# Performance work log

Hardware: AMD Instinct MI355X
Metric: run time of the kernel (lower is better)

Reference implementation:

```python
"""Two-layer interleaved hybrid trunk for a chunk-causal streaming encoder.

Layer i uses token mixer (i mod 2): 0 -> differential attention (Diff-Transformer),
1 -> DSA sparse attention (lightning indexer + top-k gathered keys). Every layer is
pre-RMSNorm token mixer + residual, then pre-RMSNorm squared-ReLU MLP + residual.
All softmax mixers use QK-norm and partial rotary (first quarter of each head dim,
theta=500000). Mixing is chunk-causal with chunks of 64 frames.

Inputs:  x (BATCH, SEQ, D_MODEL) float32, positions (BATCH, SEQ) int32, parameters
         stacked per mixer type (leading dim = number of layers using that mixer).
Output:  (BATCH, SEQ, D_MODEL)
"""
import math
import jax, jax.numpy as jnp
from jax import lax

D_MODEL = 1024
BATCH = 2
SEQ = 8192
DEPTH = 2

CHUNK = 64
Q_BLOCK = 128
ROPE_THETA = 500000.0
ROPE_FRACTION = 4
NORM_EPS = 1e-6
N_MIXERS = 2
DIFF_HEAD_DIM = 64
DIFF_HEADS = D_MODEL // (2 * DIFF_HEAD_DIM)
DIFF_V_DIM = 2 * DIFF_HEAD_DIM
DSA_HEAD_DIM = 64
DSA_HEADS = D_MODEL // DSA_HEAD_DIM
DSA_Q_RANK = D_MODEL // 4
IDX_HEADS = 8
IDX_DIM = 64
TOPK_MAX = 256
D_FF = 4 * D_MODEL

N_DIFF_LAYERS = (DEPTH + 1) // 2
N_DSA_LAYERS = DEPTH // 2


def rms_norm(x, g=None):
    xf = x.astype(jnp.float32)
    y = xf * lax.rsqrt(jnp.mean(xf * xf, axis=-1, keepdims=True) + NORM_EPS)
    if g is not None:
        y = y * g.astype(jnp.float32)
    return y.astype(x.dtype)


def rope_tables(positions, head_dim):
    rot = head_dim // ROPE_FRACTION
    inv = ROPE_THETA ** (-jnp.arange(0, rot, 2, dtype=jnp.float32) / rot)
    ang = positions.astype(jnp.float32)[..., None] * inv
    return jnp.cos(ang)[:, :, None, :], jnp.sin(ang)[:, :, None, :]


def apply_partial_rope(x, cos, sin):
    half = cos.shape[-1]
    rot = 2 * half
    x1 = x[..., :half].astype(jnp.float32)
    x2 = x[..., half:rot].astype(jnp.float32)
    r = jnp.concatenate([x1 * cos - x2 * sin, x2 * cos + x1 * sin], axis=-1).astype(x.dtype)
    return jnp.concatenate([r, x[..., rot:]], axis=-1)


def diff_attention(h, w_in, q_g, k_g, lam_q1, lam_k1, lam_q2, lam_k2, subln_g, w_out,
                   cos, sin, lam_init):
    B, S, _ = h.shape
    H, d = DIFF_HEADS, DIFF_HEAD_DIM
    proj = h @ w_in
    q, k, v = jnp.split(proj, [2 * H * d, 4 * H * d], axis=-1)
    q = apply_partial_rope(rms_norm(q.reshape(B, S, 2 * H, d), q_g), cos, sin) * (d ** -0.5)
    k = apply_partial_rope(rms_norm(k.reshape(B, S, 2 * H, d), k_g), cos, sin)
    q = q.reshape(B, S, H, 2, d)
    k = k.reshape(B, S, H, 2, d)
    v = v.reshape(B, S, H, DIFF_V_DIM)
    lam = (jnp.exp(jnp.sum(lam_q1.astype(jnp.float32) * lam_k1.astype(jnp.float32)))
           - jnp.exp(jnp.sum(lam_q2.astype(jnp.float32) * lam_k2.astype(jnp.float32)))
           + lam_init)
    n_blocks = S // Q_BLOCK
    key_chunk = jnp.arange(S) // CHUNK
    q_blocks = q.reshape(B, n_blocks, Q_BLOCK, H, 2, d).swapaxes(0, 1)

    def block(args):
        qb, start = args
        q_chunk = (start + jnp.arange(Q_BLOCK)) // CHUNK
        mask = key_chunk[None, :] <= q_chunk[:, None]
        s = jnp.einsum('bqhcd,bkhcd->bhcqk', qb, k).astype(jnp.float32)
        p = jax.nn.softmax(jnp.where(mask, s, -jnp.inf), axis=-1)
        a = p[:, :, 0] - lam * p[:, :, 1]
        return jnp.einsum('bhqk,bkhe->bqhe', a.astype(v.dtype), v)

    o = lax.map(block, (q_blocks, jnp.arange(n_blocks) * Q_BLOCK))
    o = o.swapaxes(0, 1).reshape(B, S, H, DIFF_V_DIM)
    o = rms_norm(o, subln_g) * (1.0 - lam_init)
    return o.reshape(B, S, H * DIFF_V_DIM) @ w_out


def dsa_attention(h, w_in, cq_g, w_uq, w_uq_idx, q_g, k_g, w_out, cos, sin):
    B, S, _ = h.shape
    H, d, R, HI, DI = DSA_HEADS, DSA_HEAD_DIM, DSA_Q_RANK, IDX_HEADS, IDX_DIM
    proj = h @ w_in
    c_q, k, v, k_idx, w_idx = jnp.split(
        proj, [R, R + H * d, R + 2 * H * d, R + 2 * H * d + DI], axis=-1)
    c_q = rms_norm(c_q, cq_g)
    q = (c_q @ w_uq).reshape(B, S, H, d)
    q_idx = apply_partial_rope((c_q @ w_uq_idx).reshape(B, S, HI, DI), cos, sin)
    k_idx = apply_partial_rope(rms_norm(k_idx)[:, :, None, :], cos, sin)[:, :, 0]
    w_idx = w_idx * ((HI ** -0.5) * (DI ** -0.5))
    q = apply_partial_rope(rms_norm(q, q_g), cos, sin) * (d ** -0.5)
    k = apply_partial_rope(rms_norm(k.reshape(B, S, H, d), k_g), cos, sin)
    v = v.reshape(B, S, H, d)
    topk = min(TOPK_MAX, S // 4)
    n_blocks = S // Q_BLOCK
    key_chunk = jnp.arange(S) // CHUNK
    qb_all = q.reshape(B, n_blocks, Q_BLOCK, H, d).swapaxes(0, 1)
    qib_all = q_idx.reshape(B, n_blocks, Q_BLOCK, HI, DI).swapaxes(0, 1)
    wb_all = w_idx.reshape(B, n_blocks, Q_BLOCK, HI).swapaxes(0, 1)
    gather = jax.vmap(lambda arr, ids: arr[ids])

    def block(args):
        qb, qib, wb, start = args
        q_chunk = (start + jnp.arange(Q_BLOCK)) // CHUNK
        mask = key_chunk[None, :] <= q_chunk[:, None]
        dots = jnp.einsum('bqhe,bke->bqhk', qib, k_idx).astype(jnp.float32)
        score = jnp.einsum('bqh,bqhk->bqk', wb.astype(jnp.float32), jax.nn.relu(dots))
        score = jnp.where(mask, score, -jnp.inf)
        vals, idx = lax.top_k(score, topk)
        valid = jnp.isfinite(vals)
        kg = gather(k, idx)
        vg = gather(v, idx)
        s = jnp.einsum('bqhd,bqkhd->bhqk', qb, kg).astype(jnp.float32)
        p = jax.nn.softmax(jnp.where(valid[:, None], s, -jnp.inf), axis=-1)
        return jnp.einsum('bhqk,bqkhd->bqhd', p.astype(vg.dtype), vg)

    o = lax.map(block, (qb_all, qib_all, wb_all, jnp.arange(n_blocks) * Q_BLOCK))
    o = o.swapaxes(0, 1).reshape(B, S, H * d)
    return o @ w_out


def sq_relu_mlp(h, w1, w2):
    u = jax.nn.relu(h @ w1)
    return (u * u) @ w2


def setup_inputs(seed: int = 0) -> dict:
    key = jax.random.key(seed)
    ks = iter(jax.random.split(key, 32))
    D = D_MODEL

    def nrm(shape, scale):
        return jax.random.normal(next(ks), shape, jnp.float32) * scale

    def gain(shape):
        return 1.0 + nrm(shape, 0.02)

    nA, nB = N_DIFF_LAYERS, N_DSA_LAYERS
    dsa_in = DSA_Q_RANK + 2 * DSA_HEADS * DSA_HEAD_DIM + IDX_DIM + IDX_HEADS
    x = nrm((BATCH, SEQ, D), 1.0)
    offset = jax.random.randint(next(ks), (BATCH, 1), 0, 4096, dtype=jnp.int32)
    positions = (offset + jnp.arange(SEQ, dtype=jnp.int32)[None, :]).astype(jnp.int32)
    return {
        "x": x,
        "positions": positions,
        "norm_mix": gain((DEPTH, D)),
        "norm_mlp": gain((DEPTH, D)),
        "mlp_w1": nrm((DEPTH, D, D_FF), D ** -0.5),
        "mlp_w2": nrm((DEPTH, D_FF, D), D_FF ** -0.5),
        "diff_w_in": nrm((nA, D, 6 * DIFF_HEADS * DIFF_HEAD_DIM), D ** -0.5),
        "diff_q_norm": gain((nA, DIFF_HEAD_DIM)),
        "diff_k_norm": gain((nA, DIFF_HEAD_DIM)),
        "diff_lam_q1": nrm((nA, DIFF_HEAD_DIM), 0.1),
        "diff_lam_k1": nrm((nA, DIFF_HEAD_DIM), 0.1),
        "diff_lam_q2": nrm((nA, DIFF_HEAD_DIM), 0.1),
        "diff_lam_k2": nrm((nA, DIFF_HEAD_DIM), 0.1),
        "diff_subln": gain((nA, DIFF_V_DIM)),
        "diff_w_out": nrm((nA, DIFF_HEADS * DIFF_V_DIM, D), (DIFF_HEADS * DIFF_V_DIM) ** -0.5),
        "dsa_w_in": nrm((nB, D, dsa_in), D ** -0.5),
        "dsa_cq_norm": gain((nB, DSA_Q_RANK)),
        "dsa_w_uq": nrm((nB, DSA_Q_RANK, DSA_HEADS * DSA_HEAD_DIM), DSA_Q_RANK ** -0.5),
        "dsa_w_uq_idx": nrm((nB, DSA_Q_RANK, IDX_HEADS * IDX_DIM), DSA_Q_RANK ** -0.5),
        "dsa_q_norm": gain((nB, DSA_HEAD_DIM)),
        "dsa_k_norm": gain((nB, DSA_HEAD_DIM)),
        "dsa_w_out": nrm((nB, DSA_HEADS * DSA_HEAD_DIM, D), (DSA_HEADS * DSA_HEAD_DIM) ** -0.5),
    }


def reference(x, positions, norm_mix, norm_mlp, mlp_w1, mlp_w2,
              diff_w_in, diff_q_norm, diff_k_norm, diff_lam_q1, diff_lam_k1,
              diff_lam_q2, diff_lam_k2, diff_subln, diff_w_out,
              dsa_w_in, dsa_cq_norm, dsa_w_uq, dsa_w_uq_idx, dsa_q_norm, dsa_k_norm,
              dsa_w_out):
    cos, sin = rope_tables(positions, DIFF_HEAD_DIM)
    for i in range(DEPTH):
        h = rms_norm(x, norm_mix[i])
        j = i // N_MIXERS
        if i % N_MIXERS == 0:
            lam_init = 0.8 - 0.6 * math.exp(-0.3 * i)
            mix = diff_attention(h, diff_w_in[j], diff_q_norm[j], diff_k_norm[j],
                                 diff_lam_q1[j], diff_lam_k1[j], diff_lam_q2[j],
                                 diff_lam_k2[j], diff_subln[j], diff_w_out[j],
                                 cos, sin, lam_init)
        else:
            mix = dsa_attention(h, dsa_w_in[j], dsa_cq_norm[j], dsa_w_uq[j],
                                dsa_w_uq_idx[j], dsa_q_norm[j], dsa_k_norm[j],
                                dsa_w_out[j], cos, sin)
        x = x + mix
        x = x + sq_relu_mlp(rms_norm(x, norm_mlp[i]), mlp_w1[i], mlp_w2[i])
    return x
```

## Files before the change

### kernel.hip

```cpp
#include <hip/hip_runtime.h>
#include <stdint.h>
#include <math.h>
#include <stdio.h>
#ifndef PROBE_PHASE
#define PROBE_PHASE (-1)
#endif
#define LAS __attribute__((address_space(3)))
#define GAS __attribute__((address_space(1)))
typedef unsigned short bf16_t;
typedef short bf16x8 __attribute__((ext_vector_type(8)));
typedef float f32x4 __attribute__((ext_vector_type(4)));
typedef float f32x16 __attribute__((ext_vector_type(16)));
typedef unsigned u32x4 __attribute__((ext_vector_type(4)));
typedef unsigned u32x2 __attribute__((ext_vector_type(2)));

constexpr int BATCH = 2, SEQ = 8192, DM = 1024, DFF = 4096, TOK = BATCH * SEQ;
constexpr float EPS = 1e-6f;
constexpr float LOG2E = 1.4426950408889634f;
constexpr int NIN1 = 2376, NIN1P = 2560;
constexpr size_t MiB = 1u << 20;
constexpr size_t WS_XB = 0, WS_Q = 32 * MiB, WS_K = 64 * MiB, WS_V = 96 * MiB, WS_U = 32 * MiB;
constexpr size_t WS_CQ = 160 * MiB, WS_QI = 168 * MiB, WS_KI = 184 * MiB, WS_MASK = 186 * MiB;
constexpr size_t WS_CS = 204 * MiB, WS_MISC = 205 * MiB, WS_PART = 206 * MiB, WS_CQP = 207 * MiB, WS_WIDX = 207 * MiB + 256 * 1024;
constexpr size_t WS_QIN = WS_MISC + 512 * 1024;
// ... 688 lines not shown
template <int VAR = 0> __device__ __forceinline__ void attn1_unit(LAS unsigned char* lds, const int wave, int b, int h, int qb, const bf16_t* Q, const bf16_t* __restrict__ K, const bf16_t* __restrict__ V, bf16_t* O,
                                           const unsigned long long* __restrict__ MASK, bool dry) {
    const int lane = fresh_lane(), r32 = lane & 31, hi = lane >> 5;
    const size_t rowbase = (size_t)b * SEQ;
    const int q0 = qb * 256 + wave * 32;
    const int NT = 4 * qb + 4;
    const int mylast = 4 * qb + (wave >> 1);
    const int krow = 8 * wave + (lane >> 3);
    const bf16_t* ksrc = K + (rowbase + krow) * DM + h * 64 + att_k_src_chunk(krow, lane & 7) * 8;
    const bf16_t* vsrc = V + (rowbase + krow) * DM + h * 64 + ((lane & 7) ^ (((krow >> 1) & 1) << 2)) * 8;
    const unsigned ldsb = (unsigned)(unsigned long long)lds;
    const unsigned long long* mrow = MASK + (size_t)b * 128 * SEQ + q0;
#define A1_ISSUE(t, st) do { const unsigned sb_ = (unsigned)__builtin_amdgcn_readfirstlane(ldsb + (st) * A1_STAGE); const size_t go_ = (size_t)(t) * 64 * DM; \
        glds16(ksrc + go_, sb_ + wave * 1024); glds16(vsrc + go_, sb_ + 8192 + wave * 1024); \
        glds4((const unsigned*)(mrow + (size_t)(t) * SEQ) + lane, (unsigned)__builtin_amdgcn_readfirstlane(ldsb + A1_MASK + ((st) * NWAVES + wave) * 256)); } while (0)
    bf16x8 qr[4];
    { const bf16_t* Qw = Q + (rowbase + q0) * DM + h * 64;
#pragma unroll
      for (int d0 = 0; d0 < 4; ++d0) qr[d0] = *(const bf16x8*)(Qw + (size_t)r32 * DM + d0 * 16 + hi * 8); }
    A1_ISSUE(0, 0); A1_ISSUE(1, 1);
    f32x16 o[2]; o[0] = (f32x16){}; o[1] = (f32x16){};
    f32x16 ol = (f32x16){};
    float l = 0.f;
    int koff[4], vboff[2];
    { const int sw = (r32 >> 1) & 7, q4 = (lane & 15) >> 2, vbase = (4 * hi + q4) * 128 + ((lane >> 4) & 1) * 32 + (lane & 3) * 8;
#pragma unroll
      for (int d = 0; d < 4; ++d) koff[d] = r32 * 128 + (((2 * d + hi) ^ sw) << 4);
#pragma unroll
      for (int d = 0; d < 2; ++d) vboff[d] = vbase + ((d ^ ((q4 >> 1) & 1)) << 6); }
    bf16x8 pa[4]; pa[0] = (bf16x8){}; pa[1] = (bf16x8){}; pa[2] = (bf16x8){}; pa[3] = (bf16x8){};
    int sk = 0, sv = 3;
    if (wave >= 4) __builtin_amdgcn_s_setprio(1);
    for (int t = 0; t <= NT; ++t) {
        if (VAR & 32) { asm volatile("s_waitcnt vmcnt(0) lgkmcnt(0)" ::: "memory"); } else
        if (t + 1 < NT) ATT_WAIT_BAR_N(3); else ATT_WAIT_BAR();
        if (!(VAR & 64)) if (t + 2 < NT) A1_ISSUE(t + 2, ((sk + 2) & 3));
        const unsigned long long mw = *(const LAS unsigned long long*)(lds + A1_MASK + (sk * NWAVES + wave) * 256 + r32 * 8);
        const unsigned mlo = (unsigned)mw >> (4 * hi), mhi = (unsigned)(mw >> 32) >> (4 * hi);
        if (t <= mylast + 1) {
            const LAS unsigned char* Kslot = lds + sk * A1_STAGE;
            const LAS unsigned char* Vslot = lds + (t == 0 ? 0 : sv) * A1_STAGE + 8192;
            att_step<2, true, VAR>(o, ol, pa, l, Kslot, Vslot, koff, vboff, qr, mlo, mhi, t <= mylast);
        }
        sv = sk; sk = (sk + 1) & 3;
    }
#undef A1_ISSUE
    __builtin_amdgcn_s_setprio(0);
    if (dry) asm volatile("" :: "v"(o[0]), "v"(o[1]), "v"(ol));
    if (!dry)
#pragma unroll
    for (int r = 0; r < 16; ++r) {
        const float rl = 1.0f / ol[r];
        bf16_t* op = O + (rowbase + q0 + crow(r, hi)) * DM + h * 64 + r32;
        op[0] = (bf16_t)(cvt_pk_bf16(o[0][r] * rl, 0.f) & 0xffffu); op[32] = (bf16_t)(cvt_pk_bf16(o[1][r] * rl, 0.f) & 0xffffu);
    }
    (void)l;
    ATT_WAIT_BAR();
}
__device__ __forceinline__ void attn1_phase(LAS unsigned char* lds, const int wave, unsigned char* ws, bool dry) {
    const int G = gridDim.x, bx = blockIdx.x;
    const bf16_t* Q = (const bf16_t*)(ws + WS_Q); const bf16_t* K = (const bf16_t*)(ws + WS_K); const bf16_t* V = (const bf16_t*)(ws + WS_V);
    for (int vb = bx; vb < 256; vb += G) {
        const int x = vb & 7, j = vb >> 3;
#pragma unroll 1
        for (int i = 0; i < 4; ++i) {
            const int jj = (j + 16 * (i >> 1)) & 31, qb = (i & 1) ? 31 - jj : jj, bh = 4 * x + i;
#if defined(PROBE_ATT1_VAR)
            if (dry) attn1_unit<PROBE_ATT1_VAR>(lds, wave, bh >> 4, bh & 15, qb, Q, K, V, (bf16_t*)(ws + WS_Q), (const unsigned long long*)(ws + WS_MASK), dry); else
#endif
            attn1_unit<0>(lds, wave, bh >> 4, bh & 15, qb, Q, K, V, (bf16_t*)(ws + WS_Q), (const unsigned long long*)(ws + WS_MASK), dry);
        }
    }
}
constexpr int IX_NB = 512, IX_HSTR = 513, IX_CAP = 320, IX_BSTR = 257;
constexpr int IX_HIST = 0, IX_CK = 0, IX_CI = 32 * IX_CAP * 4, IX_BM = 66560, IX_META = IX_BM + 32 * IX_BSTR * 4 + 128;
static_assert(IX_CI + 32 * IX_CAP * 2 <= IX_BM && 32 * IX_HSTR * 4 <= IX_BM && IX_META + 512 <= RING_BYTES, "indexer LDS map");

__device__ __forceinline__ void ix_abs_fma(f32x16& sc, const f32x16& d, float ah) {
#pragma unroll
    for (int r = 0; r < 16; ++r) { float t = sc[r]; asm("v_fma_f32 %0, %1, |%2|, %0" : "+v"(t) : "v"(ah), "v"(d[r])); sc[r] = t; }
}
__device__ __forceinline__ void ix_scores(f32x16& sc, const bf16x8 (&kf)[4], const bf16x8 (&qf)[8][4], const bf16x8 (&qc)[4], const float (&ah)[8]) {
    sc = (f32x16){};
#pragma unroll
    for (int s = 0; s < 4; ++s) sc = __builtin_amdgcn_mfma_f32_32x32x16_bf16(kf[s], qc[s], sc, 0, 0, 0);
    f32x16 d0 = (f32x16){}, d1;
#pragma unroll
    for (int s = 0; s < 4; ++s) d0 = __builtin_amdgcn_mfma_f32_32x32x16_bf16(kf[s], qf[0][s], d0, 0, 0, 0);
    asm volatile("" : "+v"(sc), "+v"(d0));
    __builtin_amdgcn_sched_barrier(0);
#pragma unroll
    for (int h = 0; h < 8; h += 2) {
        d1 = (f32x16){};
#pragma unroll
        for (int s = 0; s < 4; ++s) d1 = __builtin_amdgcn_mfma_f32_32x32x16_bf16(kf[s], qf[h + 1][s], d1, 0, 0, 0);
        asm volatile("" : "+v"(d1), "+v"(d0), "+v"(sc));
        __builtin_amdgcn_sched_barrier(0);
        ix_abs_fma(sc, d0, ah[h]);
        asm volatile("" : "+v"(sc));
        __builtin_amdgcn_sched_barrier(0);
        if (h + 2 < 8) {
            d0 = (f32x16){};
#pragma unroll
            for (int s = 0; s < 4; ++s) d0 = __builtin_amdgcn_mfma_f32_32x32x16_bf16(kf[s], qf[h + 2][s], d0, 0, 0, 0);
            asm volatile("" : "+v"(d0), "+v"(d1), "+v"(sc));
        } else {
            asm volatile("s_nop 15\n\ts_nop 3" : "+v"(d1), "+v"(sc));
        }
        __builtin_amdgcn_sched_barrier(0);
        ix_abs_fma(sc, d1, ah[h + 1]);
        asm volatile("" : "+v"(sc));
        __builtin_amdgcn_sched_barrier(0);
    }
}
__device__ __forceinline__ void ix_combine(bf16x8 (&qc)[4], const bf16x8 (&qf)[8][4], const float (&ah)[8]) {
#pragma unroll
    for (int s = 0; s < 4; ++s) {
        float acc[8];
#pragma unroll
        for (int j = 0; j < 8; ++j) acc[j] = 0.f;
#pragma unroll
        for (int h = 0; h < 8; ++h)
#pragma unroll
            for (int j = 0; j < 8; ++j) acc[j] = __builtin_fmaf(ah[h], __uint_as_float((unsigned)(unsigned short)qf[h][s][j] << 16), acc[j]);
        u32x4 w; w.x = cvt_pk_bf16(acc[0], acc[1]); w.y = cvt_pk_bf16(acc[2], acc[3]); w.z = cvt_pk_bf16(acc[4], acc[5]); w.w = cvt_pk_bf16(acc[6], acc[7]);
        qc[s] = __builtin_bit_cast(bf16x8, w);
    }
}
__device__ __forceinline__ int ix_bin(float sc, float Rs, float scale) {
    const int b = (int)__builtin_fmaf(sc, scale, Rs);
    return b < 0 ? 0 : (b > IX_NB - 1 ? IX_NB - 1 : b);
}
__device__ __forceinline__ void ix_loadk(bf16x8 (&kf)[4], const bf16_t* KIb, int kt, int r32, int hi) {
    const bf16_t* p = KIb + (size_t)(kt * 32 + r32) * 64 + hi * 8;
#pragma unroll
    for (int s = 0; s < 4; ++s) kf[s] = *(const bf16x8*)(p + s * 16);
}

__device__ __forceinline__ void idx_unit(LAS unsigned char* lds, const int wave, unsigned char* ws, int b, int qt, const int dry) {
    const int lane = fresh_lane(), r32 = lane & 31, hi = lane >> 5, tid = wave * 64 + lane;
    const int chunk = qt >> 1;
    const size_t tok0 = (size_t)b * SEQ + (size_t)qt * 32;
    unsigned* MASK32 = (unsigned*)(ws + WS_MASK);
    if (chunk < 4) {
        if (!dry) for (int t = wave; t <= chunk; t += 8) MASK32[((size_t)(b * 128 + t) * SEQ + qt * 32 + r32) * 2 + hi] = 0xFFFFFFFFu;
        return;
    }
    const bf16_t* KIb = (const bf16_t*)(ws + WS_KI) + (size_t)b * SEQ * 64;
    LAS unsigned* HIST = (LAS unsigned*)(lds + IX_HIST);
    LAS float* CK = (LAS float*)(lds + IX_CK);
    LAS unsigned short* CI = (LAS unsigned short*)(lds + IX_CI);
    LAS unsigned* BM = (LAS unsigned*)(lds + IX_BM);
    LAS int* META = (LAS int*)(lds + IX_META);
#define IX_LOADQ(qf) do { const bf16_t* qp_ = (const bf16_t*)(ws + WS_QI) + (tok0 + r32) * 512 + hi * 8; \
        _Pragma("unroll") for (int h = 0; h < 8; ++h) _Pragma("unroll") for (int s = 0; s < 4; ++s) qf[h][s] = *(const bf16x8*)(qp_ + h * 64 + s * 16); } while (0)
    float a[8]; float R;
    { const float* np = (const float*)(ws + WS_QIN) + (tok0 + r32) * 8;
      const f32x4 n0 = *(const f32x4*)np, n1 = *(const f32x4*)(np + 4);
#pragma unroll
      for (int h = 0; h < 4; ++h) { a[h] = 0.5f * n0[h]; a[4 + h] = 0.5f * n1[h]; }
      R = (((fabsf(n0[0]) + fabsf(n0[1])) + (fabsf(n0[2]) + fabsf(n0[3]))) + ((fabsf(n1[0]) + fabsf(n1[1])) + (fabsf(n1[2]) + fabsf(n1[3])))) * 1.03f;
      R = fmaxf(R, 1e-30f); }
    const float scale = (float)(IX_NB / 2) / R, Rs = (float)(IX_NB / 2);
    const int nkt = 2 * (chunk + 1);
    for (int i = tid; i < 32 * IX_HSTR; i += NWAVES * 64) HIST[i] = 0u;
    for (int i = tid; i < 32 * IX_BSTR; i += NWAVES * 64) BM[i] = 0u;
    if (tid < 128) META[tid] = 0;
    LDS_WAIT(); __builtin_amdgcn_s_barrier(); asm volatile("" ::: "memory");
    {
        bf16x8 qf[8][4]; IX_LOADQ(qf);
        bf16x8 qc[4]; ix_combine(qc, qf, a);
        bf16x8 kf[4], kn[4];
        if (wave < nkt) ix_loadk(kf, KIb, wave, r32, hi);
#pragma unroll 1
        for (int kt = wave; kt < nkt; kt += 8) {
            if (kt + 8 < nkt) ix_loadk(kn, KIb, kt + 8, r32, hi);
            f32x16 sc;
            ix_scores(sc, kf, qf, qc, a);
#pragma unroll
            for (int r = 0; r < 16; ++r) {
                const int bin = ix_bin(sc[r], Rs, scale);
                __hip_atomic_fetch_add(HIST + r32 * IX_HSTR + bin, 1u, __ATOMIC_RELAXED, __HIP_MEMORY_SCOPE_WORKGROUP);
            }
#pragma unroll
            for (int s = 0; s < 4; ++s) kf[s] = kn[s];
        }
    }
    LDS_WAIT(); __builtin_amdgcn_s_barrier(); asm volatile("" ::: "memory");
#pragma unroll 1
    for (int i = 0; i < 4; ++i) {
        const int q = wave * 4 + i;
        int lane8 = 8 * lane; asm volatile("" : "+v"(lane8));
        unsigned wv[8]; unsigned c = 0;
#pragma unroll
        for (int w = 0; w < 8; ++w) { wv[w] = HIST[q * IX_HSTR + lane8 + w]; c += wv[w]; }
        unsigned x = c;
#pragma unroll
        for (int off = 1; off < 64; off <<= 1) { const unsigned y = __shfl_down(x, off); if (lane + off < 64) x += y; }
        const unsigned sx = x - c;
        if (sx < 256u && x >= 256u) {
            unsigned cum = sx; int found = 0, tb = 0, kr = 0, tc = 0;
#pragma unroll
            for (int w = 7; w >= 0; --w) {
                if (!found) { if (cum + wv[w] >= 256u) { found = 1; tb = lane8 + w; kr = 256 - (int)cum; tc = (int)wv[w]; } else cum += wv[w]; }
            }
            META[q] = tb; META[32 + q] = kr; META[64 + q] = tc;
        }
    }
    LDS_WAIT(); __builtin_amdgcn_s_barrier(); asm volatile("" ::: "memory");
    if (dry == 1) return;
    {
        const int tb = META[r32];
        bf16x8 qf[8][4]; IX_LOADQ(qf);
        bf16x8 qc[4]; ix_combine(qc, qf, a);
        bf16x8 kf[4], kn[4];
        if (wave < nkt) ix_loadk(kf, KIb, wave, r32, hi);
#pragma unroll 1
        for (int kt = wave; kt < nkt; kt += 8) {
            if (kt + 8 < nkt) ix_loadk(kn, KIb, kt + 8, r32, hi);
            f32x16 sc;
            ix_scores(sc, kf, qf, qc, a);
            unsigned bits = 0u;
#pragma unroll
            for (int r = 0; r < 16; ++r) {
                const int bin = ix_bin(sc[r], Rs, scale);
                const int pos = (r & 3) + 8 * (r >> 2);
                if (bin > tb) bits |= 1u << pos;
                if (bin == tb) {
                    const int p = __hip_atomic_fetch_add(META + 96 + r32, 1, __ATOMIC_RELAXED, __HIP_MEMORY_SCOPE_WORKGROUP);
                    if (p < IX_CAP) { CK[r32 * IX_CAP + p] = sc[r]; CI[r32 * IX_CAP + p] = (unsigned short)(kt * 32 + pos + 4 * hi); }
                }
            }
            bits <<= 4 * hi;
            bits |= __shfl_xor(bits, 32);
            if (hi == 0) BM[r32 * IX_BSTR + kt] = bits;
#pragma unroll
            for (int s = 0; s < 4; ++s) kf[s] = kn[s];
        }
    }
    LDS_WAIT(); __builtin_amdgcn_s_barrier(); asm volatile("" ::: "memory");
    if (dry == 2) return;
#pragma unroll 1
    for (int i = 0; i < 4; ++i) {
        const int q = wave * 4 + i;
        int c = META[96 + q]; c = c > IX_CAP ? IX_CAP : c;
        const int kr = META[32 + q];
        unsigned key[5]; int idx[5]; bool val[5];
#pragma unroll
        for (int sl = 0; sl < 5; ++sl) {
            const int e = lane + 64 * sl; val[sl] = e < c;
            const unsigned u = val[sl] ? __float_as_uint(CK[q * IX_CAP + e]) : 0u;
            key[sl] = (u & 0x80000000u) ? ~u : (u | 0x80000000u);
            idx[sl] = val[sl] ? (int)CI[q * IX_CAP + e] : 0x7fffffff;
        }
        unsigned prefix = 0u;
#pragma unroll 1
        for (int bit = 31; bit >= 0; --bit) {
            const unsigned trial = prefix | (1u << bit); int cnt = 0;
#pragma unroll
            for (int sl = 0; sl < 5; ++sl) cnt += __popcll(__ballot(val[sl] && key[sl] >= trial));
            if (cnt >= kr) prefix = trial;
        }
        int cgt = 0, ceq = 0;
#pragma unroll
        for (int sl = 0; sl < 5; ++sl) { cgt += __popcll(__ballot(val[sl] && key[sl] > prefix)); ceq += __popcll(__ballot(val[sl] && key[sl] == prefix)); }
        const int need = kr - cgt;
        int ithr = 0x7fffffff;
        if (need < ceq) {
            int pre = 0;
#pragma unroll 1
            for (int bit = 12; bit >= 0; --bit) {
                const int trial = pre | (1 << bit); int cnt = 0;
#pragma unroll
                for (int sl = 0; sl < 5; ++sl) cnt += __popcll(__ballot(val[sl] && key[sl] == prefix && idx[sl] < trial));
                if (cnt < need) pre = trial;
            }
            ithr = pre;
        }
#pragma unroll
        for (int sl = 0; sl < 5; ++sl)
            if (val[sl] && (key[sl] > prefix || (key[sl] == prefix && idx[sl] <= ithr)))
                __hip_atomic_fetch_or(BM + q * IX_BSTR + (idx[sl] >> 5), 1u << (idx[sl] & 31), __ATOMIC_RELAXED, __HIP_MEMORY_SCOPE_WORKGROUP);
    }
    LDS_WAIT(); __builtin_amdgcn_s_barrier(); asm volatile("" ::: "memory");
#undef IX_LOADQ
    if (dry) return;
    for (int t = wave; t <= chunk; t += 8) MASK32[((size_t)(b * 128 + t) * SEQ + qt * 32 + r32) * 2 + hi] = BM[r32 * IX_BSTR + 2 * t + hi];
    LDS_WAIT(); __builtin_amdgcn_s_barrier(); asm volatile("" ::: "memory");
}
__device__ __forceinline__ void idx_phase(LAS unsigned char* lds, const int wave, unsigned char* ws) {
    for (int v = blockIdx.x; v < 256; v += gridDim.x) {
        const int b = v >> 7, j = v & 127;
#pragma unroll 1
        for (int u = 0; u < 2; ++u) idx_unit(lds, wave, ws, b, u ? 255 - j : j, 0);
#if defined(PROBE_IDX_DRY)
#pragma unroll 1
        for (int u = 0; u < 4; ++u) idx_unit(lds, wave, ws, b, (u & 1) ? 255 - j : j, PROBE_IDX_DRY);
#endif
    }
}
struct Args { const float* in[22]; float* out; unsigned char* ws; int ph_lo, ph_hi, coop, pad; };
enum Phase { P_PRO = 0, P_IN0, P_ATT0, P_OUT0, P_UP0, P_DN0, P_IN1, P_QUP, P_IDX, P_ATT1, P_OUT1, P_UP1, P_DN1, P_N, P_BRIDGE = 20 };

template <class Epi> __device__ __forceinline__ void run_gemm(LAS unsigned char* lds, const int wave, const bf16_t* A, const bf16_t* Bt, int N, int K, const Epi& E) {
    pg8::Gemm g{A, Bt, TOK, N, K}; pg8::StaticOrder S; S.init(TOK, N, (int)gridDim.x, (int)blockIdx.x);
    pg8::gemm_phase<Epi, pg8::StaticOrder, true, true>(lds, g, S, E, wave, fresh_lane());
}

__global__ void __launch_bounds__(NWAVES * 64, 2) mk_fwd(Args args) {
    extern __shared__ __attribute__((aligned(16))) unsigned char lds_raw[];
    LAS unsigned char* lds = (LAS unsigned char*)lds_raw;
    const int wave = __builtin_amdgcn_readfirstlane(threadIdx.x >> 6);
    const int G = gridDim.x;
    unsigned char* ws = args.ws;
    const int lo = args.ph_lo, hi = args.ph_hi;
    volatile LAS unsigned* MISC = (volatile LAS unsigned*)(lds + MISC_OFF);
    { const int tid = wave * 64 + fresh_lane(); for (int u = tid; u < (LDS_BYTES - RING_BYTES) / 4; u += NWAVES * 64) ((LAS unsigned*)(lds + RING_BYTES))[u] = 0u; }
    __syncthreads();
    XcdBarrier bar; bar.bar = (unsigned*)(ws + WS_CTL); bar.x = 0; bar.st = nullptr;
    if (args.coop) bar = xcd_barrier_post((unsigned*)(ws + WS_CTL), MISC + 8);
#define IN(k) (lo <= (k) && (k) < hi)
#define NREP(k) ((PROBE_PHASE == (k)) ? 3 : 1)
#define SEAM(k) do { if (args.coop && IN(k) && IN((k) + 1)) xcd_barrier(bar, wave); } while (0)
    LAS float* ETBL = (LAS float*)(lds + EPI_TBL_OFF + wave * 512);
    bf16_t* XB = (bf16_t*)(ws + WS_XB); bf16_t* QB = (bf16_t*)(ws + WS_Q); bf16_t* KB = (bf16_t*)(ws + WS_K); bf16_t* VB = (bf16_t*)(ws + WS_V); bf16_t* UB = (bf16_t*)(ws + WS_U);
    float* PART = (float*)(ws + WS_PART); float* CS = (float*)(ws + WS_CS); float* LAM = (float*)(ws + WS_MISC);

    if (IN(P_PRO)) for (int rep_ = 0; rep_ < NREP(P_PRO); ++rep_) {
        const int lane = fresh_lane(), tid = wave * 64 + lane;
        LAS float* scr = (LAS float*)(lds + wave * 16384);
        const int gw = blockIdx.x * NWAVES + wave, NGW = G * NWAVES;
        const float* nmix = args.in[2]; const float* nmlp = args.in[3];
        int base = 0;
#define DOJOB(W_, gain_, WT_, K_, N_, Npad_, roff_) do { const int nblk = (Npad_) / 32, nitems = ((K_) / 64) * nblk; \
            for (int it = (gw - base % NGW + NGW) % NGW; it < nitems; it += NGW) p0_transpose_item((W_), (K_), (N_), (gain_), (bf16_t*)(ws + (WT_)), (roff_), scr, it, nblk, lane); \
            base += nitems; } while (0)
        DOJOB(args.in[6], nmix, WS_WIN0, DM, 3072, 3072, 0);
        DOJOB(args.in[14], (const float*)nullptr, WS_WOUT0, DM, DM, DM, 0);
        DOJOB(args.in[4], nmlp, WS_W1_0, DM, DFF, DFF, 0);
        DOJOB(args.in[5], (const float*)nullptr, WS_W2_0, DFF, DM, DM, 0);
        DOJOB(args.in[15], nmix + DM, WS_WIN1, DM, NIN1, NIN1P, 0);
        DOJOB(args.in[17], args.in[16], WS_WUQ, 256, DM, DM, 0);
        DOJOB(args.in[18], args.in[16], WS_WUQ, 256, 512, 512, 1024);
        DOJOB(args.in[21], (const float*)nullptr, WS_WOUT1, DM, DM, DM, 0);
        DOJOB(args.in[4] + (size_t)DM * DFF, nmlp + DM, WS_W1_1, DM, DFF, DFF, 0);
        DOJOB(args.in[5] + (size_t)DM * DFF, (const float*)nullptr, WS_W2_1, DFF, DM, DM, 0);
#undef DOJOB
        if (TOK % (4 * NGW) == 0) { for (int m = gw; m < TOK; m += 4 * NGW) rows_to_bf16<4>(args.in[0], XB, PART, m, NGW, lane); }
        else { for (int m = gw; m < TOK; m += NGW) rows_to_bf16<1>(args.in[0], XB, PART, m, NGW, lane); }
        const int* pos = (const int*)args.in[1];
        for (int t = blockIdx.x * (NWAVES * 64) + tid; t < TOK * 8; t += G * NWAVES * 64) {
            const int tok = t >> 3, i = t & 7;
            const float inv = (float)pow(500000.0, -(double)i / 8.0);
            const float ang = (float)pos[tok] * inv;
            CS[tok * 16 + i] = (float)cos((double)ang); CS[tok * 16 + 8 + i] = (float)sin((double)ang);
        }
        if (blockIdx.x == 0 && tid == 0) {
            float s1 = 0.f, s2 = 0.f;
            for (int i = 0; i < 64; ++i) { s1 += args.in[9][i] * args.in[10][i]; s2 += args.in[11][i] * args.in[12][i]; }
            LAM[0] = expf(s1) - expf(s2) + 0.2f;
        }
    }
    SEAM(P_PRO);
    if (IN(P_BRIDGE)) {
        const int lane = fresh_lane();
        const int gw = blockIdx.x * NWAVES + wave, NGW = G * NWAVES;
        for (int m = gw; m < TOK; m += NGW) rows_to_bf16<1>(args.out, XB, PART, m, NGW, lane);
    }
    if (IN(P_IN0)) { for (int rep_ = 0; rep_ < NREP(P_IN0); ++rep_) { EpiQKV0 E{PART, CS, args.in[7], args.in[8], QB, (size_t)(WS_K - WS_Q) / 2, 0.125f * LOG2E, ETBL}; run_gemm(lds, wave, XB, (const bf16_t*)(ws + WS_WIN0), 3072, DM, E); } }
    SEAM(P_IN0);
    if (IN(P_ATT0)) { for (int rep_ = NREP(P_ATT0) - 1; rep_ >= 0; --rep_) attn0_phase(lds, wave, ws, args.in[13], rep_ != 0); }
    SEAM(P_ATT0);
    if (IN(P_OUT0)) { for (int rep_ = 0; rep_ < NREP(P_OUT0); ++rep_) { EpiResidT<true, false> E{nullptr, XB, nullptr, XB, PART}; run_gemm(lds, wave, QB, (const bf16_t*)(ws + WS_WOUT0), DM, DM, E); } }
    SEAM(P_OUT0);
    if (IN(P_UP0)) { for (int rep_ = 0; rep_ < NREP(P_UP0); ++rep_) { EpiUp E{PART, UB, ETBL}; run_gemm(lds, wave, XB, (const bf16_t*)(ws + WS_W1_0), DFF, DM, E); } }
    SEAM(P_UP0);
    if (IN(P_DN0)) { for (int rep_ = NREP(P_DN0) - 1; rep_ >= 0; --rep_) { EpiResidT<true, false> E{nullptr, XB, nullptr, rep_ ? (bf16_t*)(ws + WS_CQ) : XB, PART}; run_gemm(lds, wave, UB, (const bf16_t*)(ws + WS_W2_0), DM, DFF, E); } }
    SEAM(P_DN0);
    if (IN(P_IN1)) { for (int rep_ = 0; rep_ < NREP(P_IN1); ++rep_) { EpiIn1 E{PART, CS, args.in[20], (bf16_t*)(ws + WS_CQ), (float*)(ws + WS_CQP), KB, VB, (bf16_t*)(ws + WS_KI), (float*)(ws + WS_WIDX), 0.35355339059327373f * 0.125f, ETBL};
        run_gemm(lds, wave, XB, (const bf16_t*)(ws + WS_WIN1), NIN1P, DM, E); } }
    SEAM(P_IN1);
    if (IN(P_QUP)) { for (int rep_ = 0; rep_ < NREP(P_QUP); ++rep_) { EpiQup E{(const float*)(ws + WS_CQP), CS, args.in[19], (const float*)(ws + WS_WIDX), QB, (bf16_t*)(ws + WS_QI), (float*)(ws + WS_QIN), 0.125f * LOG2E, ETBL};
        run_gemm(lds, wave, (const bf16_t*)(ws + WS_CQ), (const bf16_t*)(ws + WS_WUQ), 1536, 256, E); } }
    SEAM(P_QUP);
    if (IN(P_IDX)) { for (int rep_ = 0; rep_ < NREP(P_IDX); ++rep_) { idx_phase(lds, wave, ws); } }
    SEAM(P_IDX);
    if (IN(P_ATT1)) { for (int rep_ = NREP(P_ATT1) - 1; rep_ >= 0; --rep_) attn1_phase(lds, wave, ws, rep_ != 0); }
    SEAM(P_ATT1);
    if (IN(P_OUT1)) { for (int rep_ = NREP(P_OUT1) - 1; rep_ >= 0; --rep_) { EpiResidT<true, false> E{nullptr, XB, nullptr, rep_ ? (bf16_t*)(ws + WS_CQ) : XB, PART}; run_gemm(lds, wave, QB, (const bf16_t*)(ws + WS_WOUT1), DM, DM, E); } }
    SEAM(P_OUT1);
    if (IN(P_UP1)) { for (int rep_ = 0; rep_ < NREP(P_UP1); ++rep_) { EpiUp E{PART, UB, ETBL}; run_gemm(lds, wave, XB, (const bf16_t*)(ws + WS_W1_1), DFF, DM, E); } }
    SEAM(P_UP1);
    if (IN(P_DN1)) { for (int rep_ = 0; rep_ < NREP(P_DN1); ++rep_) { EpiResidT<true, true> E{nullptr, XB, args.out, nullptr, nullptr}; run_gemm(lds, wave, UB, (const bf16_t*)(ws + WS_W2_1), DM, DFF, E); } }
#undef IN
#undef SEAM
}

static int g_mk_ready = 0;
static void mk_launch(hipStream_t st, void* const* d_in, void* d_out, void* d_ws, int lo, int hi, int coop) {
    if (!g_mk_ready) { (void)hipFuncSetAttribute((const void*)mk_fwd, hipFuncAttributeMaxDynamicSharedMemorySize, LDS_BYTES); g_mk_ready = 1; }
    Args a{};
    for (int i = 0; i < 22; ++i) a.in[i] = (const float*)d_in[i];
    a.out = (float*)d_out; a.ws = (unsigned char*)d_ws; a.ph_lo = lo; a.ph_hi = hi; a.coop = coop; a.pad = 0;
    hipLaunchKernelGGL(mk_fwd, dim3(256), dim3(NWAVES * 64), LDS_BYTES, st, a);
}

extern "C" void kernel_launch(void* const* d_in, const int* in_sizes, int n_in, void* d_out, int out_size, void* d_ws, size_t ws_size, hipStream_t stream) {
    static int grid = 0;
    if (grid == 0) {
        int dev = 0, cus = 0, per_cu = 0;
        (void)hipGetDevice(&dev);
        (void)hipDeviceGetAttribute(&cus, hipDeviceAttributeMultiprocessorCount, dev);
        (void)hipFuncSetAttribute((const void*)mk_fwd, hipFuncAttributeMaxDynamicSharedMemorySize, LDS_BYTES);
        (void)hipOccupancyMaxActiveBlocksPerMultiprocessor(&per_cu, (const void*)mk_fwd, NWAVES * 64, LDS_BYTES);
        if (per_cu < 1) per_cu = 1;
        if (per_cu > 1) per_cu = 1;
        grid = cus * per_cu; if (grid > 256) grid = 256; if (grid < 1) grid = 1;
        if (ws_size < WS_END) { fprintf(stderr, "kernel_launch: workspace too small (%zu)\n", ws_size); }
    }
    (void)hipMemsetAsync((char*)d_ws + WS_CTL, 0, CTL_BYTES, stream);
    Args a{};
    for (int i = 0; i < 22; ++i) a.in[i] = (const float*)d_in[i];
    a.out = (float*)d_out; a.ws = (unsigned char*)d_ws; a.ph_lo = 0; a.ph_hi = P_N; a.coop = 1; a.pad = 0;
    void* kargs[] = {&a};
    hipError_t e = hipLaunchCooperativeKernel((const void*)mk_fwd, dim3(grid), dim3(NWAVES * 64), kargs, LDS_BYTES, stream);
    if (e != hipSuccess) fprintf(stderr, "cooperative launch failed: %s (grid %d)\n", hipGetErrorString(e), grid);
}
```

Measured before the change: 1.923 ms.

## Replace IN1/QUP grid barrier with per-row-block counters and reordered tiles

```diff
diff --git a/kernel.hip b/kernel.hip
--- a/kernel.hip
+++ b/kernel.hip
@@ -1014,6 +1014,29 @@
 struct Args { const float* in[22]; float* out; unsigned char* ws; int ph_lo, ph_hi, coop, pad; };
 enum Phase { P_PRO = 0, P_IN0, P_ATT0, P_OUT0, P_UP0, P_DN0, P_IN1, P_QUP, P_IDX, P_ATT1, P_OUT1, P_UP1, P_DN1, P_N, P_BRIDGE = 20 };
 
+constexpr int CTL_ROWCNT = 4096;
+struct In1Order : pg8::StaticOrder {
+    unsigned* cnt;
+    __device__ __forceinline__ bool next(int i, pg8::Unit& u) const { if (!pg8::StaticOrder::next(i, u)) return false; u.pn = (u.pn == 1) ? 9 : (u.pn == 9) ? 1 : u.pn; return true; }
+    __device__ __forceinline__ void a_ready(const pg8::Unit&) const {}
+    __device__ __forceinline__ void done(const pg8::Unit& u) const {
+        if (u.pn == 0 || u.pn == 9) {
+            asm volatile("s_waitcnt vmcnt(0)" ::: "memory");
+            __builtin_amdgcn_fence(__ATOMIC_RELEASE, "agent");
+            asm volatile("s_waitcnt vmcnt(0)" ::: "memory");
+            if (fresh_lane() == 0) (void)xb_add(&cnt[u.pm * 16], 1u);
+        }
+    }
+};
+__device__ __forceinline__ void qup_wait_rows(const pg8::StaticOrder& S, unsigned* cnt, unsigned* tmo) {
+#pragma unroll 1
+    for (int i = 0; i < 4; ++i) {
+        pg8::Unit u; if (!S.next(i, u)) break;
+        unsigned sp = 0;
+        while (xb_ld(&cnt[u.pm * 16]) < 16u) { __builtin_amdgcn_s_sleep(1); if ((++sp & 255u) == 0u) { if (xb_ld(tmo)) break; if (sp > XB_SPIN_CAP) { atomicAdd(tmo, 1u); break; } } }
+    }
+    __builtin_amdgcn_fence(__ATOMIC_ACQUIRE, "agent");
+}
 template <class Epi> __device__ __forceinline__ void run_gemm(LAS unsigned char* lds, const int wave, const bf16_t* A, const bf16_t* Bt, int N, int K, const Epi& E) {
     pg8::Gemm g{A, Bt, TOK, N, K}; pg8::StaticOrder S; S.init(TOK, N, (int)gridDim.x, (int)blockIdx.x);
     pg8::gemm_phase<Epi, pg8::StaticOrder, true, true>(lds, g, S, E, wave, fresh_lane());
@@ -1090,10 +1113,13 @@
     if (IN(P_DN0)) { for (int rep_ = NREP(P_DN0) - 1; rep_ >= 0; --rep_) { EpiResidT<true, false> E{nullptr, XB, nullptr, rep_ ? (bf16_t*)(ws + WS_CQ) : XB, PART}; run_gemm(lds, wave, UB, (const bf16_t*)(ws + WS_W2_0), DM, DFF, E); } }
     SEAM(P_DN0);
     if (IN(P_IN1)) { for (int rep_ = 0; rep_ < NREP(P_IN1); ++rep_) { EpiIn1 E{PART, CS, args.in[20], (bf16_t*)(ws + WS_CQ), (float*)(ws + WS_CQP), KB, VB, (bf16_t*)(ws + WS_KI), (float*)(ws + WS_WIDX), 0.35355339059327373f * 0.125f, ETBL};
-        run_gemm(lds, wave, XB, (const bf16_t*)(ws + WS_WIN1), NIN1P, DM, E); } }
-    SEAM(P_IN1);
+        pg8::Gemm g{XB, (const bf16_t*)(ws + WS_WIN1), TOK, NIN1P, DM}; In1Order S; S.init(TOK, NIN1P, G, (int)blockIdx.x); S.cnt = (unsigned*)(ws + WS_CTL) + CTL_ROWCNT;
+        pg8::gemm_phase<EpiIn1, In1Order, true, true>(lds, g, S, E, wave, fresh_lane()); } }
     if (IN(P_QUP)) { for (int rep_ = 0; rep_ < NREP(P_QUP); ++rep_) { EpiQup E{(const float*)(ws + WS_CQP), CS, args.in[19], (const float*)(ws + WS_WIDX), QB, (bf16_t*)(ws + WS_QI), (float*)(ws + WS_QIN), 0.125f * LOG2E, ETBL};
-        run_gemm(lds, wave, (const bf16_t*)(ws + WS_CQ), (const bf16_t*)(ws + WS_WUQ), 1536, 256, E); } }
+        const int c = (int)blockIdx.x, cm = (G % 8 == 0) ? ((c & 7) | ((G / 8 - 1 - (c >> 3)) << 3)) : c;
+        pg8::Gemm g{(const bf16_t*)(ws + WS_CQ), (const bf16_t*)(ws + WS_WUQ), TOK, 1536, 256}; pg8::StaticOrder S; S.init(TOK, 1536, G, cm);
+        qup_wait_rows(S, (unsigned*)(ws + WS_CTL) + CTL_ROWCNT, (unsigned*)(ws + WS_CTL) + XB_TMO);
+        pg8::gemm_phase<EpiQup, pg8::StaticOrder, true, true>(lds, g, S, E, wave, fresh_lane()); } }
     SEAM(P_QUP);
     if (IN(P_IDX)) { for (int rep_ = 0; rep_ < NREP(P_IDX); ++rep_) { idx_phase(lds, wave, ws); } }
     SEAM(P_IDX);
```

Result: no change. 1.910 ms (-0.7%).
